# Kernel tuning notes

Hardware: AMD Instinct MI355X
Metric: run time of the kernel (lower is better)

Reference implementation:

```python
"""Hybrid decoder layer with parallel head groups (Hymba-style integration).

Each layer: adaLN(c)-modulated pre-RMSNorm -> ONE combined input projection whose
columns are partitioned into
  * MoBA block-sparse causal attention group (8 heads x 64, rotary): q, k, v, SiLU gate
  * Griffin RG-LRU group (8 block-diagonal channel groups x 64): x branch, SiLU gate
Each group output is RMS-normalised (Hymba-style branch normalisation), multiplied by its
SiLU gate, concatenated over head groups, and sent through ONE output projection; the
result is added to the residual stream scaled by the adaLN gate. A final RMSNorm closes
the trunk.

Inputs:  x (BATCH, SEQ, D_MODEL) float32, c (BATCH, D_MODEL) float32, per-layer weights.
Output:  (BATCH, SEQ, D_MODEL).
"""
import jax, jax.numpy as jnp
from jax import lax

D_MODEL = 1024
BATCH = 32
SEQ = 2048
DEPTH = 1

ATTN_HEADS = 8
HEAD_DIM = 64
ATTN_WIDTH = ATTN_HEADS * HEAD_DIM
LRU_WIDTH = D_MODEL - ATTN_WIDTH
LRU_BLOCKS = 8
LRU_BLOCK_DIM = LRU_WIDTH // LRU_BLOCKS
MIX_WIDTH = ATTN_WIDTH + LRU_WIDTH
IN_WIDTH = 4 * ATTN_WIDTH + 2 * LRU_WIDTH
MOBA_BLOCK = 256
MOBA_TOPK = 3
QUERY_CHUNK = 8
CONV_WIDTH = 4
LRU_C = 8.0
ROPE_THETA = 10000.0
EPS = 1e-6


def rmsnorm(x, gain):
    xf = x.astype(jnp.float32)
    y = xf * lax.rsqrt(jnp.mean(xf * xf, axis=-1, keepdims=True) + EPS)
    return (y * gain.astype(jnp.float32)).astype(x.dtype)


def rope_tables(seq_len):
    pos = jnp.arange(seq_len, dtype=jnp.float32)
    inv_freq = ROPE_THETA ** (-jnp.arange(0, HEAD_DIM, 2, dtype=jnp.float32) / HEAD_DIM)
    ang = pos[:, None] * inv_freq[None, :]
    return jnp.cos(ang), jnp.sin(ang)


def apply_rope(t, cos, sin):
    tf = t.astype(jnp.float32)
    t1, t2 = tf[..., : HEAD_DIM // 2], tf[..., HEAD_DIM // 2:]
    c, s = cos[None, :, None, :], sin[None, :, None, :]
    return jnp.concatenate([t1 * c - t2 * s, t2 * c + t1 * s], axis=-1).astype(t.dtype)


def moba_attention(q, k, v):
    """Causal MoBA attention. q, k, v: (B, S, H, Dh) -> (B, S, H, Dh)."""
    B, S, H, Dh = q.shape
    n_blk = -(-S // MOBA_BLOCK)
    s_pad = n_blk * MOBA_BLOCK
    pad = ((0, 0), (0, s_pad - S), (0, 0), (0, 0))
    q, k, v = [jnp.pad(t, pad).transpose(0, 2, 1, 3) for t in (q, k, v)]
    k_blk = k.reshape(B, H, n_blk, MOBA_BLOCK, Dh)
    v_blk = v.reshape(B, H, n_blk, MOBA_BLOCK, Dh)
    k_mean = jnp.mean(k_blk.astype(jnp.float32), axis=3).astype(q.dtype)

    q_blk_id = jnp.arange(s_pad) // MOBA_BLOCK
    gate = jnp.einsum('bhsd,bhnd->bhsn', q, k_mean).astype(jnp.float32)
    fully_past = jnp.arange(n_blk)[None, :] < q_blk_id[:, None]
    gate = jnp.where(fully_past, gate, -jnp.inf)
    k_eff = min(MOBA_TOPK, n_blk)
    _, sel_idx = lax.top_k(gate, k_eff)
    n_valid = jnp.minimum(q_blk_id, k_eff)
    sel_valid = jnp.arange(k_eff)[None, :] < n_valid[:, None]

    scale = Dh ** -0.5
    gather_blocks = jax.vmap(jax.vmap(lambda blocks, idx: blocks[idx]))

    def attend_chunk(ci):
        start = ci * QUERY_CHUNK
        q_c = lax.dynamic_slice_in_dim(q, start, QUERY_CHUNK, axis=2)
        idx_c = lax.dynamic_slice_in_dim(sel_idx, start, QUERY_CHUNK, axis=2)
        valid_c = lax.dynamic_slice_in_dim(sel_valid, start, QUERY_CHUNK, axis=0)
        blk_start = (start // MOBA_BLOCK) * MOBA_BLOCK
        k_own = lax.dynamic_slice_in_dim(k, blk_start, MOBA_BLOCK, axis=2)
        v_own = lax.dynamic_slice_in_dim(v, blk_start, MOBA_BLOCK, axis=2)
        qpos = start + jnp.arange(QUERY_CHUNK)
        kpos = blk_start + jnp.arange(MOBA_BLOCK)
        s_own = jnp.einsum('bhqd,bhkd->bhqk', q_c, k_own).astype(jnp.float32) * scale
        s_own = jnp.where(kpos[None, :] <= qpos[:, None], s_own, -jnp.inf)
        k_g = gather_blocks(k_blk, idx_c)
        v_g = gather_blocks(v_blk, idx_c)
        s_sel = jnp.einsum('bhqd,bhqjkd->bhqjk', q_c, k_g).astype(jnp.float32) * scale
        s_sel = jnp.where(valid_c[:, :, None], s_sel, -jnp.inf)
        s_sel = s_sel.reshape(B, H, QUERY_CHUNK, k_eff * MOBA_BLOCK)
        p = jax.nn.softmax(jnp.concatenate([s_own, s_sel], axis=-1), axis=-1).astype(v.dtype)
        p_own = p[..., :MOBA_BLOCK]
        p_sel = p[..., MOBA_BLOCK:].reshape(B, H, QUERY_CHUNK, k_eff, MOBA_BLOCK)
        return (jnp.einsum('bhqk,bhkd->bhqd', p_own, v_own)
                + jnp.einsum('bhqjk,bhqjkd->bhqd', p_sel, v_g))

    n_chunks = s_pad // QUERY_CHUNK
    out = lax.map(attend_chunk, jnp.arange(n_chunks))
    out = out.transpose(1, 0, 3, 2, 4).reshape(B, s_pad, H, Dh)
    return out[:, :S]


def causal_depthwise_conv(x, w, b):
    out = lax.conv_general_dilated(
        x, w[:, None, :], window_strides=(1,), padding=[(CONV_WIDTH - 1, 0)],
        dimension_numbers=('NWC', 'WIO', 'NWC'), feature_group_count=x.shape[-1])
    return out + b


def rg_lru(x, w_r, b_r, w_i, b_i, lam):
    """Griffin RG-LRU. x: (B,S,LRU_WIDTH) -> (B,S,LRU_WIDTH)."""
    B, S, W = x.shape
    xb = x.reshape(B, S, LRU_BLOCKS, LRU_BLOCK_DIM)
    r = jax.nn.sigmoid((jnp.einsum('bsgi,gij->bsgj', xb, w_r) + b_r).astype(jnp.float32)).reshape(B, S, W)
    i = jax.nn.sigmoid((jnp.einsum('bsgi,gij->bsgj', xb, w_i) + b_i).astype(jnp.float32)).reshape(B, S, W)
    log_a = -LRU_C * r * jax.nn.softplus(-lam.astype(jnp.float32))
    a = jnp.exp(log_a)
    norm = jnp.sqrt(-jnp.expm1(2.0 * log_a))
    u = norm * i * x.astype(jnp.float32)

    def combine(left, right):
        a1, b1 = left
        a2, b2 = right
        return a1 * a2, a2 * b1 + b2

    _, h = lax.associative_scan(combine, (a, u), axis=1)
    return h.astype(x.dtype)


def setup_inputs(seed: int = 0) -> dict:
    key = jax.random.key(seed)
    ks = jax.random.split(key, 20)
    f32 = jnp.float32
    nrm = lambda k, shape, s: jax.random.normal(k, shape, f32) * s
    u = jax.random.uniform(ks[13], (DEPTH, LRU_WIDTH), f32, 0.9, 0.999)
    a0 = u ** (1.0 / LRU_C)
    lru_lambda = jnp.log(a0) - jnp.log1p(-a0)
    return {
        "x": nrm(ks[0], (BATCH, SEQ, D_MODEL), 1.0),
        "c": nrm(ks[1], (BATCH, D_MODEL), 1.0),
        "w_mod": nrm(ks[2], (DEPTH, D_MODEL, 3 * D_MODEL), 0.5 * D_MODEL ** -0.5),
        "b_mod": nrm(ks[3], (DEPTH, 3 * D_MODEL), 0.01),
        "norm_gain": 1.0 + nrm(ks[4], (DEPTH, D_MODEL), 0.02),
        "w_in": nrm(ks[5], (DEPTH, D_MODEL, IN_WIDTH), D_MODEL ** -0.5),
        "conv_w": nrm(ks[6], (DEPTH, CONV_WIDTH, LRU_WIDTH), CONV_WIDTH ** -0.5),
        "conv_b": nrm(ks[7], (DEPTH, LRU_WIDTH), 0.01),
        "w_rgate": nrm(ks[8], (DEPTH, LRU_BLOCKS, LRU_BLOCK_DIM, LRU_BLOCK_DIM), LRU_BLOCK_DIM ** -0.5),
        "b_rgate": nrm(ks[9], (DEPTH, LRU_BLOCKS, LRU_BLOCK_DIM), 0.01),
        "w_igate": nrm(ks[10], (DEPTH, LRU_BLOCKS, LRU_BLOCK_DIM, LRU_BLOCK_DIM), LRU_BLOCK_DIM ** -0.5),
        "b_igate": nrm(ks[11], (DEPTH, LRU_BLOCKS, LRU_BLOCK_DIM), 0.01),
        "lru_lambda": lru_lambda,
        "attn_out_gain": 1.0 + nrm(ks[14], (DEPTH, ATTN_WIDTH), 0.02),
        "lru_out_gain": 1.0 + nrm(ks[15], (DEPTH, LRU_WIDTH), 0.02),
        "w_out": nrm(ks[16], (DEPTH, MIX_WIDTH, D_MODEL), MIX_WIDTH ** -0.5),
        "final_gain": 1.0 + nrm(ks[17], (D_MODEL,), 0.02),
    }


def reference(x, c, w_mod, b_mod, norm_gain, w_in, conv_w, conv_b, w_rgate, b_rgate,
              w_igate, b_igate, lru_lambda, attn_out_gain, lru_out_gain, w_out, final_gain):
    B, S, _ = x.shape
    cos, sin = rope_tables(S)
    c_act = jax.nn.silu(c)
    splits = [ATTN_WIDTH, 2 * ATTN_WIDTH, 3 * ATTN_WIDTH, 4 * ATTN_WIDTH, 4 * ATTN_WIDTH + LRU_WIDTH]
    for l in range(DEPTH):
        mod = c_act @ w_mod[l] + b_mod[l]
        shift, scale, gate = jnp.split(mod, 3, axis=-1)
        h = rmsnorm(x, norm_gain[l]) * (1.0 + scale[:, None, :]) + shift[:, None, :]
        proj = h @ w_in[l]
        q, k, v, z_attn, x_lru, z_lru = jnp.split(proj, splits, axis=-1)

        q = apply_rope(q.reshape(B, S, ATTN_HEADS, HEAD_DIM), cos, sin)
        k = apply_rope(k.reshape(B, S, ATTN_HEADS, HEAD_DIM), cos, sin)
        v = v.reshape(B, S, ATTN_HEADS, HEAD_DIM)
        attn = moba_attention(q, k, v).reshape(B, S, ATTN_WIDTH)
        y_attn = rmsnorm(attn, attn_out_gain[l]) * jax.nn.silu(z_attn)

        xc = causal_depthwise_conv(x_lru, conv_w[l], conv_b[l])
        rec = rg_lru(xc, w_rgate[l], b_rgate[l], w_igate[l], b_igate[l], lru_lambda[l])
        y_lru = rmsnorm(rec, lru_out_gain[l]) * jax.nn.silu(z_lru)

        y = jnp.concatenate([y_attn, y_lru], axis=-1) @ w_out[l]
        x = x + gate[:, None, :] * y
    return rmsnorm(x, final_gain)
```

## Files before the change

kernel.hip:

```cpp
#include <hip/hip_runtime.h>
#include <hip/hip_cooperative_groups.h>
#include <hip/hip_bf16.h>
#include <cstdio>
#include <cstdint>
#include <cmath>
namespace cg = cooperative_groups;
namespace pg8 {
#define PG8_LAS __attribute__((address_space(3)))
typedef unsigned short bf16_t;
typedef short bf16x8 __attribute__((ext_vector_type(8)));
typedef float f32x4 __attribute__((ext_vector_type(4)));
typedef unsigned u32x4 __attribute__((ext_vector_type(4)));
constexpr int BM = 256, BK = 64, HALF = 128, HTB = HALF * BK * 2  , STAGE_BYTES = 8 * HTB, NXCD = 8, WGM = 8;

__host__ __device__ __forceinline__ int lds_byte(int r, int c) { const int st = (r >> 4) * 2 + (c >> 5), rr = r & 15, cc = c & 31, ob = rr * 64 + cc * 2; return st * 1024 + (ob ^ (((ob >> 9) & 1) << 5)); }
__host__ __device__ __forceinline__ void stage_rc(int b, int& R, int& C) { const int st = b / 1024, sb = b % 1024, swz = sb ^ (((sb >> 9) & 1) << 5); R = (st >> 1) * 16 + swz / 64; C = (st & 1) * 32 + (swz % 64) / 2; }
__host__ __device__ __forceinline__ int perm32(int rho) { const int n = rho >> 4, i = rho & 15; return 8 * (i >> 2) + 4 * n + (i & 3); }

struct Unit { int pm, pn; };
struct Gemm { const bf16_t* A; const bf16_t* Bt; int M, N, K; };

struct StaticOrder {
    int nM, nN, nwg, G, c;
    __host__ __device__ void init(int M, int N, int G_, int c_) { nM = M / BM; nN = N / BM; nwg = nM * nN; G = G_; c = c_; }
// ... 397 lines not shown
          sg+=bf2f(qr[d0][0])*k0[0]+bf2f(qr[d0][1])*k0[1]+bf2f(qr[d0][2])*k0[2]+bf2f(qr[d0][3])*k0[3]+bf2f(qr[d0][4])*k1[0]+bf2f(qr[d0][5])*k1[1]+bf2f(qr[d0][6])*k1[2]+bf2f(qr[d0][7])*k1[3]; }
        sg+=__shfl_xor(sg,32); }
      gsc[n]=sg; }
    #pragma unroll
    for(int n=0;n<7;++n){ int rank=0;
      #pragma unroll
      for(int m2=0;m2<7;++m2){ if(m2!=n) rank+=((gsc[m2]>gsc[n])||(gsc[m2]==gsc[n]&&m2<n))?1:0; }
      if(n<qb&&rank<3) selbits|=(1u<<n); } }
  WAIT_BAR(3);
  qkt(pA0,pA1,Kbase,qr,negm,r32,hi);asm volatile("s_nop 15\n\ts_nop 7":"+v"(pA0),"+v"(pA1));CMASK(pA0,pA1,0);
  START(pA0,pA1);
  _Pragma("unroll") for(int r=0;r<16;++r)pA1[r]=__builtin_amdgcn_exp2f(pA1[r]);
  WAIT_BAR(0);
  DMA_K(3,0);DMA_V(1,SLOTB);
  ROT();
  kload8(kf,kp0+sl_cur);
  WAIT_BAR(2);
  s16x4 vlo[8],vhi[8]; u32x4 pw0,pw1,pw2,pw3;
  #define PKW(P,B) cvtpk_s(P[B],P[B+1])
  #define PAF(k) __builtin_bit_cast(bf16x8,pw##k)
  #define VFR(i) (bf16x8){vlo[i][0],vlo[i][1],vlo[i][2],vlo[i][3],vhi[i][0],vhi[i][1],vhi[i][2],vhi[i][3]}
  #define PIN(x) asm volatile("":"+v"(x))
  #define MX3(a,b,c) __builtin_fmaxf(__builtin_fmaxf((a),(b)),(c))
  #define GAPA(MF,A0,A1,A2,A3,W0,W1,PW) do{ MF; sacc+=A0; sacc+=A1; sacc+=A2; sacc+=A3; PIN(sacc); W0; W1; PIN(PW); SBAR(); }while(0)
  #define EX(v) __builtin_amdgcn_exp2f(v)
  #define GAPB(MF,X,B) do{ MF; X[B]=EX(X[B]); X[B+1]=EX(X[B+1]); X[B+2]=EX(X[B+2]); X[B+3]=EX(X[B+3]); PIN(X); SBAR(); }while(0)
  #define VRD(i) do{ vlo[i]=vtr(vp_+(((i)>>2)*4096+((i)&3)*1024)); vhi[i]=vtr(vp_+(((i)>>2)*4096+((i)&3)*1024+512)); }while(0)
  #define KRD(G,j) do{ if(G){ kload2(kf,kp0+sl_next,j); SBAR(); } }while(0)
  #define STEP(C0,C1,P0,P1,t,GK,GV,GL) do{ SBAR(); \
    const lds_cptr vp_=vp0+sl_prev; \
    VRD(0); SBAR(); float sacc=(P0[0]+P0[1]); \
    GAPA(C0=__builtin_amdgcn_mfma_f32_32x32x16_bf16(kf[0],qr[0],negm,0,0,0), P0[2],P0[3],P0[4],P0[5],     pw0[0]=PKW(P0,0), pw0[1]=PKW(P0,2), pw0); \
    VRD(4); SBAR(); GAPA(C1=__builtin_amdgcn_mfma_f32_32x32x16_bf16(kf[1],qr[0],negm,0,0,0), P0[6],P0[7],P0[8],P0[9],     pw0[2]=PKW(P0,4), pw0[3]=PKW(P0,6), pw0); \
    VRD(1); SBAR(); GAPA(C0=__builtin_amdgcn_mfma_f32_32x32x16_bf16(kf[2],qr[1],C0,0,0,0),   P0[10],P0[11],P0[12],P0[13], pw1[0]=PKW(P0,8), pw1[1]=PKW(P0,10), pw1); \
    VRD(5); SBAR(); GAPA(C1=__builtin_amdgcn_mfma_f32_32x32x16_bf16(kf[3],qr[1],C1,0,0,0),   P0[14],P0[15],P1[0],P1[1],   pw1[2]=PKW(P0,12),pw1[3]=PKW(P0,14), pw1); \
    VRD(2); SBAR(); GAPA(C0=__builtin_amdgcn_mfma_f32_32x32x16_bf16(kf[4],qr[2],C0,0,0,0),   P1[2],P1[3],P1[4],P1[5],     pw2[0]=PKW(P1,0), pw2[1]=PKW(P1,2), pw2); \
    VRD(6); SBAR(); GAPA(C1=__builtin_amdgcn_mfma_f32_32x32x16_bf16(kf[5],qr[2],C1,0,0,0),   P1[6],P1[7],P1[8],P1[9],     pw2[2]=PKW(P1,4), pw2[3]=PKW(P1,6), pw2); \
    VRD(3); SBAR(); GAPA(C0=__builtin_amdgcn_mfma_f32_32x32x16_bf16(kf[6],qr[3],C0,0,0,0),   P1[10],P1[11],P1[12],P1[13], pw3[0]=PKW(P1,8), pw3[1]=PKW(P1,10), pw3); \
    VRD(7); SBAR(); GAPA(C1=__builtin_amdgcn_mfma_f32_32x32x16_bf16(kf[7],qr[3],C1,0,0,0),   P1[14],P1[15],0.f,0.f,       pw3[2]=PKW(P1,12),pw3[3]=PKW(P1,14), pw3); \
    l_reg+=sacc; \
    if(GK){DMA_K((t)+3,sl_cur);} if(GV){DMA_V((t)+1,sl_next);} \
    CMASK(C0,C1,t); \
    if((t)>=4){ const bool off_=(((selbits>>((((t)-4)>>2)&7))&1u)==0u); _Pragma("unroll") for(int r=0;r<16;++r){C0[r]=off_?-INFINITY:C0[r];C1[r]=off_?-INFINITY:C1[r];} } \
    { float a=MX3(C0[0],C0[1],C1[0]),b=MX3(C0[2],C0[3],C1[1]); a=MX3(a,C1[2],C1[3]); \
      _Pragma("unroll") for(int r=4;r<16;r+=4){a=MX3(a,C0[r],C0[r+1]);b=MX3(b,C0[r+2],C0[r+3]);a=MX3(a,C1[r],C1[r+1]);b=MX3(b,C1[r+2],C1[r+3]);} \
      float rm=__builtin_fmaxf(a,b); { auto rr=__builtin_amdgcn_permlane32_swap(__float_as_uint(rm),__float_as_uint(rm),false,false); rm=__builtin_fmaxf(__uint_as_float(rr[0]),__uint_as_float(rr[1])); } \
      resc=false; \
      if(__builtin_expect(__any(rm>(float)THRL),0)){ const float dl=__builtin_fmaxf(rm,0.f); mhat+=dl; \
        _Pragma("unroll") for(int r=0;r<16;++r){C0[r]-=dl;C1[r]-=dl;} \
        _Pragma("unroll") for(int r=0;r<16;++r)negm[r]=-mhat; asm volatile("":"+v"(negm)); \
        const float f=__builtin_amdgcn_exp2f(-dl); l_reg*=f; if(hi==0)wsf[r32]=f; resc=true; } } \
    SBAR(); \
    GAPB(o[0]=__builtin_amdgcn_mfma_f32_32x32x16_bf16(PAF(0),VFR(0),o[0],0,0,0), C0,0); \
    GAPB(o[1]=__builtin_amdgcn_mfma_f32_32x32x16_bf16(PAF(0),VFR(4),o[1],0,0,0), C0,4); \
    KRD(GL,0); GAPB(o[0]=__builtin_amdgcn_mfma_f32_32x32x16_bf16(PAF(1),VFR(1),o[0],0,0,0), C0,8); \
    KRD(GL,1); GAPB(o[1]=__builtin_amdgcn_mfma_f32_32x32x16_bf16(PAF(1),VFR(5),o[1],0,0,0), C0,12); \
    KRD(GL,2); GAPB(o[0]=__builtin_amdgcn_mfma_f32_32x32x16_bf16(PAF(2),VFR(2),o[0],0,0,0), C1,0); \
    KRD(GL,3); GAPB(o[1]=__builtin_amdgcn_mfma_f32_32x32x16_bf16(PAF(2),VFR(6),o[1],0,0,0), C1,4); \
    GAPB(o[0]=__builtin_amdgcn_mfma_f32_32x32x16_bf16(PAF(3),VFR(3),o[0],0,0,0), C1,8); \
    GAPB(o[1]=__builtin_amdgcn_mfma_f32_32x32x16_bf16(PAF(3),VFR(7),o[1],0,0,0), C1,12); \
    }while(0)
  int t=1;
  #undef CMASK
  #define CMASK(P0,P1,t) do{ if((t)<4)cmask(P0,P1,(t),qrel,hi);}while(0)
  for(;t+5<NT;t+=2){
    STEP(pB0,pB1,pA0,pA1,t,true,true,true);     WAIT_BAR(2); RESC(); ROT();
    STEP(pA0,pA1,pB0,pB1,t+1,true,true,true);   WAIT_BAR(2); RESC(); ROT();
  }
  #undef CMASK
  #define CMASK(P0,P1,t) do{ if((t)<4)cmask(P0,P1,(t),qrel,hi);}while(0)
  #define ENDW(tt) do{ if((tt)+3<NT){WAIT_BAR(2);} else if((tt)+2<NT){WAIT_BAR(1);} else {WAIT_BAR(0);} }while(0)
  for(;t+1<NT;t+=2){
    STEP(pB0,pB1,pA0,pA1,t,(t+3<NT),(t+1<NT),(t+1<NT));       ENDW(t);   RESC(); ROT();
    STEP(pA0,pA1,pB0,pB1,t+1,(t+4<NT),(t+2<NT),(t+2<NT));     ENDW(t+1); RESC(); ROT();
  }
  STEP(pB0,pB1,pA0,pA1,NT-1,false,false,false); RESC();
  { float sacc=pB0[0]+pB0[1]; _Pragma("unroll") for(int r=2;r<16;++r)sacc+=pB0[r]; _Pragma("unroll") for(int r=0;r<16;++r)sacc+=pB1[r]; l_reg+=sacc;
    pw0=(u32x4){PKW(pB0,0),PKW(pB0,2),PKW(pB0,4),PKW(pB0,6)};pw1=(u32x4){PKW(pB0,8),PKW(pB0,10),PKW(pB0,12),PKW(pB0,14)};pw2=(u32x4){PKW(pB1,0),PKW(pB1,2),PKW(pB1,4),PKW(pB1,6)};pw3=(u32x4){PKW(pB1,8),PKW(pB1,10),PKW(pB1,12),PKW(pB1,14)};
    SBAR(); pv(o,vb0+sl_cur,PAF(0),PAF(1),PAF(2),PAF(3)); }
  #undef PKW
  #undef PAF
  #undef VFR
  #undef PIN
  #undef MX3
  #undef GAPA
  #undef GAPB
  #undef EX
  #undef VRD
  #undef KRD
  #undef STEP
  #undef ENDW
  {auto rr=__builtin_amdgcn_permlane32_swap(__float_as_uint(l_reg),__float_as_uint(l_reg),false,false);l_reg=__uint_as_float(rr[0])+__uint_as_float(rr[1]);}
  int hi_e=hi,r32_e=r32; asm volatile("":"+v"(hi_e),"+v"(r32_e));
  if(hi_e==0)wsf[32+r32_e]=l_reg;asm volatile("s_waitcnt lgkmcnt(0)":::"memory");
  float rli[16];
  #pragma unroll
  for(int r=0;r<16;++r)rli[r]=__builtin_amdgcn_rcpf(wsf[32+crow(r,hi_e)]);
  const long grow0=rowbase+q0+wid*QBLK;
  { bf16*stg=(bf16*)(shm+LDS_OST)+wid*2048;
    #pragma unroll
    for(int r=0;r<16;++r){const int orow=crow(r,hi_e);
      #pragma unroll
      for(int d0=0;d0<2;++d0)stg[orow*64+d0*32+r32_e]=__float2bfloat16(o[d0][r]*rli[r]);}
    asm volatile("s_waitcnt lgkmcnt(0)":::"memory");
    #pragma unroll
    for(int i=0;i<4;++i){int lane_e=lane; asm volatile("":"+v"(lane_e)); const int row=i*8+(lane_e>>3),ch=lane_e&7; const bf16x8 v=*(const bf16x8*)(stg+row*64+ch*8); const long grow=grow0+row;
      const bf16x8 gv=*(const bf16x8*)(G+grow*DM+h*D+ch*8); float yv[8]; float ss=0.f;
      #pragma unroll
      for(int e=0;e<8;++e){const float ov=bf2f(v[e]); ss+=ov*ov; yv[e]=ov*bf2f(gv[e]);}
      ss+=__shfl_xor(ss,1); ss+=__shfl_xor(ss,2); ss+=__shfl_xor(ss,4);
      u32x4 w; w.x=cvtpk_s(yv[0],yv[1]); w.y=cvtpk_s(yv[2],yv[3]); w.z=cvtpk_s(yv[4],yv[5]); w.w=cvtpk_s(yv[6],yv[7]);
      ATTN_STORE16(Y+grow*1024+h*D+ch*8,w); if(ch==0)ssA[grow*8+h]=ss; } }
  asm volatile("s_waitcnt lgkmcnt(0)\n\ts_barrier":::"memory");
  #undef DMA_K
  #undef PHYS
  #undef DMA_V
  #undef CMASK
  #undef START
  #undef RESC
  #undef ROT
}
constexpr int ATTN_LDS_BYTES=LDS_BYTES;
struct AttnTensors { const bf16* Q; const bf16* K; const bf16* V; const bf16* G; bf16* Y; float* ssA; const float* kms; };
struct AttnUnit { int bh; int qb; };
struct StaticOrder {
  int vcu;
  __device__ __forceinline__ explicit StaticOrder(int v):vcu(v){}
  __device__ __forceinline__ bool next(int i,AttnUnit&u)const{ if(i>=8)return false; u.bh=vcu; u.qb=7-i; return true; }
  __device__ __forceinline__ void a_ready(const AttnUnit&)const{}
  __device__ __forceinline__ void done(const AttnUnit&)const{}
};
template<class Sched,int THRL=8> __device__ __forceinline__ void attn_phase(char*lds,const AttnTensors&T,const Sched&S){
  AttnUnit u;
  for(int i=0;S.next(i,u);++i){ S.a_ready(u); attn_unit<THRL>(u.bh/NHEAD,u.bh%NHEAD,u.qb,T.Q,T.K,T.V,T.G,T.Y,T.ssA,T.kms,lds); S.done(u); }
}
#undef SBAR
#undef WAIT_BAR
}
#define LAS __attribute__((address_space(3)))
typedef unsigned short bf16;
typedef unsigned v4u __attribute__((ext_vector_type(4)));
typedef float f32x4 __attribute__((ext_vector_type(4)));
typedef short bf16x8 __attribute__((ext_vector_type(8)));
constexpr int NWAVES = 8;
constexpr int NB = 32, SEQL = 2048, DMODEL = 1024, MROWS = NB * SEQL, NIN = 3072, AW = 512;
constexpr float EPSN = 1e-6f;
constexpr size_t MiB = 1u << 20;
constexpr size_t WS_KMS = 0, CTL_ZERO_BYTES = 1 * MiB;
constexpr size_t WS_WIN = 2 * MiB, WS_WOUT = 8 * MiB, WS_MOD = 10 * MiB, WS_ROPE = 11 * MiB, WS_SSA = 12 * MiB, WS_SSL = 14 * MiB, WS_SSX = 16 * MiB;
constexpr size_t WS_XN = 32 * MiB;
constexpr size_t WS_SEC = 160 * MiB, SEC_BYTES = 64 * MiB;
constexpr size_t WS_END = WS_SEC + 6 * SEC_BYTES;
constexpr int RING_BYTES = 131072, LDS_BYTES = 147456;

__device__ __forceinline__ unsigned f2bf(float f) { unsigned u = __builtin_bit_cast(unsigned, f); return (u + 0x7fffu + ((u >> 16) & 1u)) >> 16; }
__device__ __forceinline__ unsigned pk2(float lo, float hi) { return f2bf(lo) | (f2bf(hi) << 16); }
__device__ __forceinline__ float bfu2f(unsigned short v) { return __uint_as_float(((unsigned)v) << 16); }
__device__ __forceinline__ float wave_sum(float v) {
#pragma unroll
    for (int o = 1; o < 64; o <<= 1) v += __shfl_xor(v, o);
    return v;
}
__device__ __forceinline__ void p0_transpose_item(const float* W, int K, int N, bf16* WT, bool qkperm, LAS float* scr, int item, int lane) {
    const int nblk = N / 32, kb = item / nblk, nb = item % nblk, k0 = 64 * kb, n0 = 32 * nb;
#pragma unroll 8
    for (int i = 0; i < 32; ++i) { const int kk = 2 * i + (lane >> 5); scr[kk * 33 + (lane & 31)] = W[(size_t)(k0 + kk) * N + n0 + (lane & 31)]; }
    asm volatile("s_waitcnt lgkmcnt(0)" ::: "memory");
    const int c = lane & 7;
#pragma unroll
    for (int j = 0; j < 4; ++j) { const int n = (lane >> 3) + 8 * j; const LAS float* s = scr + (8 * c) * 33 + n;
        v4u o; o.x = pk2(s[0 * 33], s[1 * 33]); o.y = pk2(s[2 * 33], s[3 * 33]); o.z = pk2(s[4 * 33], s[5 * 33]); o.w = pk2(s[6 * 33], s[7 * 33]);
        int nsrc = n0 + n, ndst = nsrc;
        if (qkperm && nsrc < 1024) { const int d = nsrc & 63; ndst = (nsrc & ~63) + 32 * ((d >> 4) & 1) + 8 * ((d >> 2) & 3) + 4 * (d >> 5) + (d & 3); }
        *(v4u*)(WT + (size_t)ndst * K + k0 + 8 * c) = o; }
    asm volatile("s_waitcnt lgkmcnt(0)" ::: "memory");
}

namespace lru_body {
constexpr int T = 64;
constexpr int XS_OFF = 0, XCF_OFF = 17408, XCB_OFF = XCF_OFF + 16384, A_OFF = XCB_OFF + 9216, U_OFF = A_OFF + 16384, CAR_OFF = U_OFF + 16384, LRU_LDS = CAR_OFF + 4096;
static_assert(LRU_LDS <= RING_BYTES, "lru lds");
__device__ __forceinline__ void lru_unit(LAS unsigned char* lds, int b, int g, const bf16* XL, const bf16* ZL, bf16* Y, float* ssL,
                                         const float* conv_w, const float* conv_b, const float* w_r, const float* b_r, const float* w_i, const float* b_i, const float* lam) {
    int tid_l = threadIdx.x; asm volatile("" : "+v"(tid_l));
    const int tid = tid_l, lane = tid & 63, wid = __builtin_amdgcn_readfirstlane(tid >> 6);
    LAS float* XS = (LAS float*)(lds + XS_OFF); LAS float* XCF = (LAS float*)(lds + XCF_OFF); LAS unsigned short* XCB = (LAS unsigned short*)(lds + XCB_OFF);
    LAS float* AS = (LAS float*)(lds + A_OFF); LAS float* US = (LAS float*)(lds + U_OFF); LAS float* CAR = (LAS float*)(lds + CAR_OFF);
    const int ct = tid >> 3, cc8 = (tid & 7) * 8;
    float cw[4][8], cb[8];
#pragma unroll
    for (int e = 0; e < 8; ++e) { cb[e] = conv_b[g * 64 + cc8 + e];
#pragma unroll
        for (int j = 0; j < 4; ++j) cw[j][e] = conv_w[j * 512 + g * 64 + cc8 + e]; }
    const int fr = lane & 15, fq = lane >> 4, cgp = wid & 3, rh = wid >> 2;
    bf16x8 wrf[2], wif[2];
#pragma unroll
    for (int ks = 0; ks < 2; ++ks)
#pragma unroll
        for (int j = 0; j < 8; ++j) { const size_t wi = ((size_t)g * 64 + 32 * ks + 8 * fq + j) * 64 + 16 * cgp + fr;
            wrf[ks][j] = (short)f2bf(w_r[wi]); wif[ks][j] = (short)f2bf(w_i[wi]); }
    const int ch0 = 16 * cgp + 4 * fq;
    float brr[4], bii[4], spc[4];
#pragma unroll
    for (int r = 0; r < 4; ++r) { brr[r] = b_r[g * 64 + ch0 + r]; bii[r] = b_i[g * 64 + ch0 + r]; spc[r] = -8.0f * log1pf(expf(-lam[g * 64 + ch0 + r])); }
    const int sch = lane, sub = wid;
    float hc = 0.f;
    const size_t rowb = (size_t)b * SEQL;
    const int lr = tid >> 3, lc8 = (tid & 7) * 8;
    v4u px0, px1 = (v4u){0u, 0u, 0u, 0u};
    { const int tok = lr - 3; px0 = (v4u){0u, 0u, 0u, 0u}; if (tok >= 0) px0 = *(const v4u*)(XL + (rowb + tok) * 512 + g * 64 + lc8);
      if (tid < 24) px1 = *(const v4u*)(XL + (rowb + 61 + lr) * 512 + g * 64 + lc8); }
    for (int c = 0; c < SEQL / T; ++c) {
        const int t0 = c * T;
        { LAS float* d = XS + lr * 64 + lc8;
          d[0] = bfu2f(px0.x & 0xffff); d[1] = bfu2f(px0.x >> 16); d[2] = bfu2f(px0.y & 0xffff); d[3] = bfu2f(px0.y >> 16);
          d[4] = bfu2f(px0.z & 0xffff); d[5] = bfu2f(px0.z >> 16); d[6] = bfu2f(px0.w & 0xffff); d[7] = bfu2f(px0.w >> 16);
          if (tid < 24) { LAS float* d2 = XS + (64 + lr) * 64 + lc8;
            d2[0] = bfu2f(px1.x & 0xffff); d2[1] = bfu2f(px1.x >> 16); d2[2] = bfu2f(px1.y & 0xffff); d2[3] = bfu2f(px1.y >> 16);
            d2[4] = bfu2f(px1.z & 0xffff); d2[5] = bfu2f(px1.z >> 16); d2[6] = bfu2f(px1.w & 0xffff); d2[7] = bfu2f(px1.w >> 16); } }
        __syncthreads();
        if (c + 1 < SEQL / T) { const size_t tok = rowb + t0 + T - 3 + lr; px0 = *(const v4u*)(XL + tok * 512 + g * 64 + lc8);
            if (tid < 24) px1 = *(const v4u*)(XL + (tok + 64) * 512 + g * 64 + lc8); }
        const v4u pg = *(const v4u*)(ZL + (rowb + t0 + ct) * 512 + g * 64 + cc8);
        { float xc[8];
#pragma unroll
          for (int e = 0; e < 8; ++e) xc[e] = cb[e];
#pragma unroll
          for (int j = 0; j < 4; ++j) { const f32x4 a0 = *(const LAS f32x4*)(XS + (ct + j) * 64 + cc8), a1 = *(const LAS f32x4*)(XS + (ct + j) * 64 + cc8 + 4);
#pragma unroll
              for (int e = 0; e < 4; ++e) { xc[e] += cw[j][e] * a0[e]; xc[4 + e] += cw[j][4 + e] * a1[e]; } }
          *(LAS f32x4*)(XCF + ct * 64 + cc8) = (f32x4){xc[0], xc[1], xc[2], xc[3]}; *(LAS f32x4*)(XCF + ct * 64 + cc8 + 4) = (f32x4){xc[4], xc[5], xc[6], xc[7]};
          v4u o; o.x = pk2(xc[0], xc[1]); o.y = pk2(xc[2], xc[3]); o.z = pk2(xc[4], xc[5]); o.w = pk2(xc[6], xc[7]);
          *(LAS v4u*)(XCB + ct * 72 + cc8) = o; }
        __syncthreads();
#pragma unroll
        for (int tt = 0; tt < 2; ++tt) {
            const int tok = 32 * rh + 16 * tt + fr;
            f32x4 dr = (f32x4){0.f, 0.f, 0.f, 0.f}, di = (f32x4){0.f, 0.f, 0.f, 0.f};
#pragma unroll
            for (int ks = 0; ks < 2; ++ks) { const bf16x8 xf = *(const LAS bf16x8*)(XCB + tok * 72 + 32 * ks + 8 * fq);
                dr = __builtin_amdgcn_mfma_f32_16x16x32_bf16(wrf[ks], xf, dr, 0, 0, 0); di = __builtin_amdgcn_mfma_f32_16x16x32_bf16(wif[ks], xf, di, 0, 0, 0); }
            const f32x4 xv = *(const LAS f32x4*)(XCF + tok * 64 + ch0);
            f32x4 av, uv;
#pragma unroll
            for (int r = 0; r < 4; ++r) { const float rg = 1.0f / (1.0f + __expf(-(dr[r] + brr[r]))), ig = 1.0f / (1.0f + __expf(-(di[r] + bii[r])));
                const float la = rg * spc[r]; av[r] = __expf(la); uv[r] = sqrtf(-expm1f(2.0f * la)) * ig * xv[r]; }
            *(LAS f32x4*)(AS + tok * 64 + ch0) = av; *(LAS f32x4*)(US + tok * 64 + ch0) = uv;
        }
        __syncthreads();
        float a8[8], u8[8]; float P = 1.f, H = 0.f;
#pragma unroll
        for (int i = 0; i < 8; ++i) { a8[i] = AS[(8 * sub + i) * 64 + sch]; u8[i] = US[(8 * sub + i) * 64 + sch]; H = a8[i] * H + u8[i]; P *= a8[i]; }
        CAR[sub * 64 + sch] = P; CAR[512 + sub * 64 + sch] = H;
        __syncthreads();
        { float h = hc, hin = hc;
#pragma unroll
          for (int s = 0; s < 8; ++s) { const float Ps = CAR[s * 64 + sch], Hs = CAR[512 + s * 64 + sch]; if (s == sub) hin = h; h = Ps * h + Hs; }
          hc = h; h = hin;
#pragma unroll
          for (int i = 0; i < 8; ++i) { h = a8[i] * h + u8[i]; US[(8 * sub + i) * 64 + sch] = h; } }
        __syncthreads();
        { const f32x4 r0 = *(const LAS f32x4*)(US + ct * 64 + cc8), r1 = *(const LAS f32x4*)(US + ct * 64 + cc8 + 4);
          float ss = (r0[0] * r0[0] + r0[1] * r0[1]) + (r0[2] * r0[2] + r0[3] * r0[3]) + (r1[0] * r1[0] + r1[1] * r1[1]) + (r1[2] * r1[2] + r1[3] * r1[3]);
          ss += __shfl_xor(ss, 1); ss += __shfl_xor(ss, 2); ss += __shfl_xor(ss, 4);
          v4u o; o.x = pk2(r0[0] * bfu2f(pg.x & 0xffff), r0[1] * bfu2f(pg.x >> 16)); o.y = pk2(r0[2] * bfu2f(pg.y & 0xffff), r0[3] * bfu2f(pg.y >> 16));
          o.z = pk2(r1[0] * bfu2f(pg.z & 0xffff), r1[1] * bfu2f(pg.z >> 16)); o.w = pk2(r1[2] * bfu2f(pg.w & 0xffff), r1[3] * bfu2f(pg.w >> 16));
          const size_t row = rowb + t0 + ct;
          *(v4u*)(Y + row * 1024 + 512 + g * 64 + cc8) = o;
          if ((tid & 7) == 0) ssL[row * 8 + g] = ss; }
    }
    __syncthreads();
}
}

struct Args { const float* in[17]; float* out; unsigned char* ws; };
__global__ void __launch_bounds__(NWAVES * 64, 2) hymba_fwd(Args args) {
    extern __shared__ __attribute__((aligned(16))) unsigned char lds_raw[];
    cg::grid_group grid = cg::this_grid();
    LAS unsigned char* lds = (LAS unsigned char*)lds_raw;
    const int tid = threadIdx.x, lane = tid & 63, wave = __builtin_amdgcn_readfirstlane(tid >> 6);
    const int G = gridDim.x, bx = blockIdx.x;
    unsigned char* ws = args.ws;
    const float* x = args.in[0]; const float* cin = args.in[1]; const float* w_mod = args.in[2]; const float* b_mod = args.in[3]; const float* norm_gain = args.in[4];
    const float* w_in = args.in[5]; const float* conv_w = args.in[6]; const float* conv_b = args.in[7]; const float* w_rg = args.in[8]; const float* b_rg = args.in[9];
    const float* w_ig = args.in[10]; const float* b_ig = args.in[11]; const float* lam = args.in[12]; const float* gA = args.in[13]; const float* gL = args.in[14];
    const float* w_out = args.in[15]; const float* final_gain = args.in[16];
    float* out = args.out;
    float* KMS = (float*)(ws + WS_KMS); bf16* WIN = (bf16*)(ws + WS_WIN); bf16* WOUT = (bf16*)(ws + WS_WOUT); float* MOD = (float*)(ws + WS_MOD);
    float* ROPEC = (float*)(ws + WS_ROPE); float* ROPES = ROPEC + 2048 * 32; float* SSA = (float*)(ws + WS_SSA); float* SSL = (float*)(ws + WS_SSL); float* SSX = (float*)(ws + WS_SSX);
    bf16* XN = (bf16*)(ws + WS_XN); bf16* Y = XN; bf16* SEC = (bf16*)(ws + WS_SEC);
    bf16* QB_ = SEC; bf16* KB_ = SEC + 1 * (SEC_BYTES / 2); bf16* VB_ = SEC + 2 * (SEC_BYTES / 2); bf16* ZA_ = SEC + 3 * (SEC_BYTES / 2); bf16* XL_ = SEC + 4 * (SEC_BYTES / 2); bf16* ZL_ = SEC + 5 * (SEC_BYTES / 2);
    const int gw = bx * NWAVES + wave, NGW = G * NWAVES;

    {
        LAS float* scr = (LAS float*)(lds + wave * 16384);
        constexpr int I_IN = (DMODEL / 64) * (NIN / 32), I_OUT = (DMODEL / 64) * (DMODEL / 32);
        for (int it = gw; it < I_IN + I_OUT; it += NGW) {
            if (it < I_IN) p0_transpose_item(w_in, DMODEL, NIN, WIN, true, scr, it, lane);
            else p0_transpose_item(w_out, DMODEL, DMODEL, WOUT, false, scr, it - I_IN, lane);
        }
        for (int e = bx * 512 + tid; e < 2048 * 32; e += G * 512) {
            const int pos = e >> 5, i = e & 31;
            const float invf = (float)exp2(-(double)(2 * i) / 64.0 * 13.287712379549449);
            const float ang = (float)pos * invf;
            double a = (double)ang; const double n2 = rint(a * 0.15915494309189535); a = (a - n2 * 6.283185307179586) - n2 * 2.4492935982947064e-16;
            double a2 = a * a, sc = 1.0, cc = 1.0, ts = 1.0, tc = 1.0;
            for (int k = 1; k <= 15; ++k) { tc = -tc * a2 / (double)((2 * k - 1) * (2 * k)); ts = -ts * a2 / (double)((2 * k) * (2 * k + 1)); cc += tc; sc += ts; }
            ROPEC[e] = (float)cc; ROPES[e] = (float)(sc * a);
        }
        __syncthreads();
        if (bx < 48) {
            LAS float* cs = (LAS float*)lds;
            for (int idx = tid; idx < 32768; idx += 512) { const int bb = idx >> 10, k = idx & 1023; const float v = cin[idx]; cs[k * 32 + bb] = v / (1.0f + expf(-v)); }
            __syncthreads();
            const int n = bx * 64 + lane;
            float acc[32];
#pragma unroll
            for (int i = 0; i < 32; ++i) acc[i] = 0.f;
            for (int k = wave * 128; k < wave * 128 + 128; ++k) {
                const float w = w_mod[(size_t)k * 3072 + n];
#pragma unroll
                for (int b4 = 0; b4 < 8; ++b4) { const f32x4 cv = *(const LAS f32x4*)(cs + k * 32 + 4 * b4);
                    acc[4 * b4 + 0] += w * cv[0]; acc[4 * b4 + 1] += w * cv[1]; acc[4 * b4 + 2] += w * cv[2]; acc[4 * b4 + 3] += w * cv[3]; }
            }
            __syncthreads();
            LAS float* red = (LAS float*)lds;
#pragma unroll
            for (int i = 0; i < 32; ++i) red[(wave * 32 + i) * 64 + lane] = acc[i];
            __syncthreads();
            for (int o = tid; o < 2048; o += 512) { const int bb = o >> 6, col = o & 63; float s = b_mod[bx * 64 + col];
#pragma unroll
                for (int kg = 0; kg < 8; ++kg) s += red[(kg * 32 + bb) * 64 + col];
                MOD[bb * 3072 + bx * 64 + col] = s; }
            __syncthreads();
        }
    }
    grid.sync();
    for (int gwi = gw; gwi < MROWS / 32; gwi += NGW) {
        const int bb = gwi >> 6;
        f32x4 ca[4], cbv[4];
#pragma unroll
        for (int j = 0; j < 4; ++j) { const int col = 4 * lane + 256 * j; const f32x4 gn = *(const f32x4*)(norm_gain + col), sc = *(const f32x4*)(MOD + bb * 3072 + 1024 + col);
            ca[j] = gn * (sc + 1.0f); cbv[j] = *(const f32x4*)(MOD + bb * 3072 + col); }
        for (int r = 0; r < 32; ++r) {
            const size_t row = (size_t)gwi * 32 + r; const f32x4* xr = (const f32x4*)(x + row * 1024) + lane;
            f32x4 v[4]; float s = 0.f;
#pragma unroll
            for (int j = 0; j < 4; ++j) { v[j] = xr[64 * j]; s += (v[j][0] * v[j][0] + v[j][1] * v[j][1]) + (v[j][2] * v[j][2] + v[j][3] * v[j][3]); }
            const float rinv = 1.0f / sqrtf(wave_sum(s) * (1.0f / 1024.0f) + EPSN);
            unsigned long long* o8 = (unsigned long long*)(XN + row * 1024) + lane;
#pragma unroll
            for (int j = 0; j < 4; ++j) { const f32x4 hh = v[j] * rinv * ca[j] + cbv[j];
                o8[64 * j] = (unsigned long long)pk2(hh[0], hh[1]) | ((unsigned long long)pk2(hh[2], hh[3]) << 32); }
        }
    }
    grid.sync();
    {
        pg8::Gemm g{XN, WIN, MROWS, NIN, DMODEL}; pg8::StaticOrder S; S.init(MROWS, NIN, G, bx);
        pg8::EpiIn E{SEC, SEC_BYTES / 2, ROPEC, ROPES, KMS, gA, gL};
#ifndef SKIP_P1
        pg8::gemm_phase<pg8::EpiIn, pg8::StaticOrder, PG8_ALIGN, PG8_SP2>(lds, g, S, E);
#endif
    }
    grid.sync();
    {
        const int vcu = (G % 8 == 0) ? (bx % 8) * (G / 8) + bx / 8 : bx;
        for (int uu = vcu; uu < 256; uu += G) {
#ifndef SKIP_LRU
            lru_body::lru_unit(lds, uu >> 3, uu & 7, XL_, ZL_, Y, SSL, conv_w, conv_b, w_rg, b_rg, w_ig, b_ig, lam);
#endif
        }
        const attn_body::AttnTensors AT{(const attn_body::bf16*)QB_, (const attn_body::bf16*)KB_, (const attn_body::bf16*)VB_, (const attn_body::bf16*)ZA_, (attn_body::bf16*)Y, SSA, KMS};
        for (int uu = vcu; uu < 256; uu += G) {
            const attn_body::StaticOrder S(uu);
#ifndef SKIP_ATT
            attn_body::attn_phase<attn_body::StaticOrder>((char*)lds_raw, AT, S);
#endif
        }
    }
    grid.sync();
    {
        pg8::Gemm g{Y, WOUT, MROWS, DMODEL, DMODEL}; pg8::StaticOrder S; S.init(MROWS, DMODEL, G, bx);
        pg8::EpiOut E{x, out, MOD + 2048, SSA, SSL, SSX};
#ifndef SKIP_P3
        pg8::gemm_phase<pg8::EpiOut, pg8::StaticOrder, PG8_ALIGN, PG8_SP2>(lds, g, S, E);
#endif
    }
    grid.sync();
    for (int gwi = gw; gwi < MROWS / 32; gwi += NGW) {
        f32x4 fg[4];
#pragma unroll
        for (int j = 0; j < 4; ++j) fg[j] = *(const f32x4*)(final_gain + 4 * lane + 256 * j);
        for (int r = 0; r < 32; ++r) {
            const size_t row = (size_t)gwi * 32 + r; f32x4* xr = (f32x4*)(out + row * 1024) + lane;
            const f32x4* sp = (const f32x4*)(SSX + row * 16); const f32x4 s0 = sp[0], s1 = sp[1], s2 = sp[2], s3 = sp[3];
            const float ss = (((s0[0] + s0[1]) + (s0[2] + s0[3])) + ((s1[0] + s1[1]) + (s1[2] + s1[3]))) + (((s2[0] + s2[1]) + (s2[2] + s2[3])) + ((s3[0] + s3[1]) + (s3[2] + s3[3])));
            const float rinv = 1.0f / sqrtf(ss * (1.0f / 1024.0f) + EPSN);
#pragma unroll
            for (int j = 0; j < 4; ++j) { const f32x4 v = xr[64 * j]; xr[64 * j] = v * rinv * fg[j]; }
        }
    }
}

extern "C" void kernel_launch(void* const* d_in, const int* in_sizes, int n_in, void* d_out, int out_size, void* d_ws, size_t ws_size, hipStream_t stream) {
    static int grid = 0;
    if (grid == 0) {
        if (n_in != 17 || out_size != MROWS * DMODEL || ws_size < WS_END) { fprintf(stderr, "kernel_launch: unexpected shapes (n_in %d out %d ws %zu)\n", n_in, out_size, ws_size); grid = -1; return; }
        int dev = 0, cus = 0, per_cu = 0;
        if (hipGetDevice(&dev) != hipSuccess || hipDeviceGetAttribute(&cus, hipDeviceAttributeMultiprocessorCount, dev) != hipSuccess) { grid = -1; return; }
        if (hipFuncSetAttribute((const void*)hymba_fwd, hipFuncAttributeMaxDynamicSharedMemorySize, LDS_BYTES) != hipSuccess) { fprintf(stderr, "kernel_launch: hipFuncSetAttribute failed\n"); grid = -1; return; }
        if (hipOccupancyMaxActiveBlocksPerMultiprocessor(&per_cu, (const void*)hymba_fwd, NWAVES * 64, LDS_BYTES) != hipSuccess || per_cu < 1) { fprintf(stderr, "kernel_launch: occupancy query says %d\n", per_cu); per_cu = 1; }
        (void)hipGetLastError();
        grid = cus;
        if (grid > 256) grid = 256;
    }
    if (grid < 0) return;
    (void)hipMemsetAsync((char*)d_ws + WS_KMS, 0, CTL_ZERO_BYTES, stream);
    Args a{};
    for (int i = 0; i < 17; ++i) a.in[i] = (const float*)d_in[i];
    a.out = (float*)d_out; a.ws = (unsigned char*)d_ws;
    void* params[] = {&a};
    hipError_t e = hipLaunchCooperativeKernel((const void*)hymba_fwd, dim3(grid), dim3(NWAVES * 64), params, LDS_BYTES, stream);
    if (e != hipSuccess) fprintf(stderr, "kernel_launch: cooperative launch failed: %s (grid %d)\n", hipGetErrorString(e), grid);
}
```

Before: 1.451 ms.

## Replace cooperative grid syncs with hierarchical per-XCD atomic barrier

```diff
diff --git a/kernel.hip b/kernel.hip
--- a/kernel.hip
+++ b/kernel.hip
@@ -573,6 +573,7 @@
 constexpr size_t WS_SEC = 160 * MiB, SEC_BYTES = 64 * MiB;
 constexpr size_t WS_END = WS_SEC + 6 * SEC_BYTES;
 constexpr int RING_BYTES = 131072, LDS_BYTES = 147456;
+constexpr size_t WS_BAR = 768 * 1024;
 
 __device__ __forceinline__ unsigned f2bf(float f) { unsigned u = __builtin_bit_cast(unsigned, f); return (u + 0x7fffu + ((u >> 16) & 1u)) >> 16; }
 __device__ __forceinline__ unsigned pk2(float lo, float hi) { return f2bf(lo) | (f2bf(hi) << 16); }
@@ -595,6 +596,74 @@
         if (qkperm && nsrc < 1024) { const int d = nsrc & 63; ndst = (nsrc & ~63) + 32 * ((d >> 4) & 1) + 8 * ((d >> 2) & 3) + 4 * (d >> 5) + (d & 3); }
         *(v4u*)(WT + (size_t)ndst * K + k0 + 8 * c) = o; }
     asm volatile("s_waitcnt lgkmcnt(0)" ::: "memory");
+}
+
+#define XB_TMO      128
+#define XB_XCNT(j)  (256  + 64 * (j))
+#define XB_XSUB(j)  (1280 + 64 * (j))
+#define XB_XGEN(j)  (2304 + 64 * (j))
+#define XB_TOP      3328
+#define XB_TOPGEN   3392
+#define XCD_BAR_WORDS 3456
+#define XB_SPIN_CAP (1u << 18)
+
+__device__ __forceinline__ unsigned xb_ld(unsigned* p)              { return __hip_atomic_load(p, __ATOMIC_RELAXED, __HIP_MEMORY_SCOPE_AGENT); }
+__device__ __forceinline__ unsigned xb_add(unsigned* p, unsigned v) { return __hip_atomic_fetch_add(p, v, __ATOMIC_RELAXED, __HIP_MEMORY_SCOPE_AGENT); }
+__device__ __forceinline__ unsigned xb_xcc_id() { return (unsigned)__builtin_amdgcn_s_getreg((3 << 11) | 20) & 0xFu; }
+#define XB_SPIN(cond, bar) do { unsigned _sp = 0; while (cond) { __builtin_amdgcn_s_sleep(1); \
+    if ((++_sp & 255u) == 0u) { if (xb_ld(&(bar)[XB_TMO])) break; if (_sp > XB_SPIN_CAP) { atomicAdd(&(bar)[XB_TMO], 1u); break; } } } } while (0)
+
+struct XcdBarrier {
+    unsigned* bar; unsigned x;
+    volatile LAS unsigned* st;
+};
+
+__device__ __forceinline__ XcdBarrier xcd_barrier_post(unsigned* bar, volatile LAS unsigned* st) {
+    XcdBarrier b; b.bar = bar; b.x = xb_xcc_id(); b.st = st;
+    if (threadIdx.x == 0) (void)xb_add(&bar[XB_XCNT(b.x)], 1u);
+    return b;
+}
+__device__ __forceinline__ void xcd_barrier_complete(unsigned* bar, unsigned x, unsigned& nloc, unsigned& nx) {
+    const unsigned G = gridDim.x * gridDim.y * gridDim.z;
+    unsigned sum, cnt, mine, sp = 0u;
+    for (;;) {
+        sum = 0u; cnt = 0u; mine = 0u;
+#pragma unroll
+        for (unsigned j = 0; j < 16; ++j) { const unsigned c = xb_ld(&bar[XB_XCNT(j)]); sum += c; cnt += (c > 0u) ? 1u : 0u; mine = (j == x) ? c : mine; }
+        if (sum == G) break;
+        __builtin_amdgcn_s_sleep(1);
+        if ((++sp & 255u) == 0u) { if (xb_ld(&bar[XB_TMO])) break; if (sp > XB_SPIN_CAP) { atomicAdd(&bar[XB_TMO], 1u); break; } }
+    }
+    nloc = mine > 0u ? mine : 1u; nx = cnt > 0u ? cnt : 1u;
+}
+
+__device__ __forceinline__ void xcd_barrier(const XcdBarrier& b) {
+    asm volatile("s_waitcnt vmcnt(0)" ::: "memory");
+    __syncthreads();
+    if (threadIdx.x == 0) {
+        unsigned* bar = b.bar;
+        __builtin_amdgcn_s_waitcnt(0);
+        unsigned nloc = b.st[0], nx = b.st[1];
+        if (nloc == 0u) { xcd_barrier_complete(bar, b.x, nloc, nx); b.st[0] = nloc; b.st[1] = nx; }
+        const unsigned old = xb_add(&bar[XB_XSUB(b.x)], 1u);
+        const unsigned gen = old / nloc;
+        if (old + 1u == (gen + 1u) * nloc) {
+            __builtin_amdgcn_fence(__ATOMIC_RELEASE, "agent");
+            asm volatile("s_waitcnt vmcnt(0)" ::: "memory");
+            const unsigned og = xb_add(&bar[XB_TOP], 1u);
+            const unsigned tg = og / nx;
+            if (og + 1u == (tg + 1u) * nx) xb_add(&bar[XB_TOPGEN], 1u);
+            else XB_SPIN(xb_ld(&bar[XB_TOPGEN]) == tg, bar);
+            __builtin_amdgcn_fence(__ATOMIC_ACQUIRE, "agent");
+            xb_add(&bar[XB_XGEN(b.x)], 1u);
+            asm volatile("s_waitcnt vmcnt(0)" ::: "memory");
+        } else {
+            XB_SPIN(xb_ld(&bar[XB_XGEN(b.x)]) == gen, bar);
+            __builtin_amdgcn_fence(__ATOMIC_ACQUIRE, "agent");
+            asm volatile("s_waitcnt vmcnt(0)" ::: "memory");
+        }
+    }
+    __syncthreads();
 }
 
 namespace lru_body {
@@ -694,6 +763,24 @@
 }
 }
 
+#ifndef REP_P0
+#define REP_P0 1
+#endif
+#ifndef REP_XN
+#define REP_XN 1
+#endif
+#ifndef REP_P1
+#define REP_P1 1
+#endif
+#ifndef REP_LRU
+#define REP_LRU 1
+#endif
+#ifndef REP_ATT
+#define REP_ATT 1
+#endif
+#ifndef REP_P3
+#define REP_P3 1
+#endif
 struct Args { const float* in[17]; float* out; unsigned char* ws; };
 __global__ void __launch_bounds__(NWAVES * 64, 2) hymba_fwd(Args args) {
     extern __shared__ __attribute__((aligned(16))) unsigned char lds_raw[];
@@ -712,8 +799,11 @@
     bf16* XN = (bf16*)(ws + WS_XN); bf16* Y = XN; bf16* SEC = (bf16*)(ws + WS_SEC);
     bf16* QB_ = SEC; bf16* KB_ = SEC + 1 * (SEC_BYTES / 2); bf16* VB_ = SEC + 2 * (SEC_BYTES / 2); bf16* ZA_ = SEC + 3 * (SEC_BYTES / 2); bf16* XL_ = SEC + 4 * (SEC_BYTES / 2); bf16* ZL_ = SEC + 5 * (SEC_BYTES / 2);
     const int gw = bx * NWAVES + wave, NGW = G * NWAVES;
-
-    {
+    for (int u = tid; u < (LDS_BYTES - RING_BYTES) / 4; u += NWAVES * 64) ((LAS unsigned*)(lds + RING_BYTES))[u] = 0u;
+    __syncthreads();
+    XcdBarrier bar = xcd_barrier_post((unsigned*)(ws + WS_BAR), (volatile LAS unsigned*)(lds + RING_BYTES + 320) + 8);
+
+    for (int rep_ = 0; rep_ < REP_P0; ++rep_) {
         LAS float* scr = (LAS float*)(lds + wave * 16384);
         constexpr int I_IN = (DMODEL / 64) * (NIN / 32), I_OUT = (DMODEL / 64) * (DMODEL / 32);
         for (int it = gw; it < I_IN + I_OUT; it += NGW) {
@@ -757,6 +847,7 @@
         }
     }
     grid.sync();
+    for (int rep_ = 0; rep_ < REP_XN; ++rep_)
     for (int gwi = gw; gwi < MROWS / 32; gwi += NGW) {
         const int bb = gwi >> 6;
         f32x4 ca[4], cbv[4];
@@ -775,23 +866,25 @@
                 o8[64 * j] = (unsigned long long)pk2(hh[0], hh[1]) | ((unsigned long long)pk2(hh[2], hh[3]) << 32); }
         }
     }
-    grid.sync();
-    {
+    xcd_barrier(bar);
+    for (int rep_ = 0; rep_ < REP_P1; ++rep_) {
         pg8::Gemm g{XN, WIN, MROWS, NIN, DMODEL}; pg8::StaticOrder S; S.init(MROWS, NIN, G, bx);
         pg8::EpiIn E{SEC, SEC_BYTES / 2, ROPEC, ROPES, KMS, gA, gL};
 #ifndef SKIP_P1
         pg8::gemm_phase<pg8::EpiIn, pg8::StaticOrder, PG8_ALIGN, PG8_SP2>(lds, g, S, E);
 #endif
     }
-    grid.sync();
+    xcd_barrier(bar);
     {
         const int vcu = (G % 8 == 0) ? (bx % 8) * (G / 8) + bx / 8 : bx;
+        for (int rep_ = 0; rep_ < REP_LRU; ++rep_)
         for (int uu = vcu; uu < 256; uu += G) {
 #ifndef SKIP_LRU
             lru_body::lru_unit(lds, uu >> 3, uu & 7, XL_, ZL_, Y, SSL, conv_w, conv_b, w_rg, b_rg, w_ig, b_ig, lam);
 #endif
         }
         const attn_body::AttnTensors AT{(const attn_body::bf16*)QB_, (const attn_body::bf16*)KB_, (const attn_body::bf16*)VB_, (const attn_body::bf16*)ZA_, (attn_body::bf16*)Y, SSA, KMS};
+        for (int rep_ = 0; rep_ < REP_ATT; ++rep_)
         for (int uu = vcu; uu < 256; uu += G) {
             const attn_body::StaticOrder S(uu);
 #ifndef SKIP_ATT
@@ -799,15 +892,15 @@
 #endif
         }
     }
-    grid.sync();
-    {
+    xcd_barrier(bar);
+    for (int rep_ = 0; rep_ < REP_P3; ++rep_) {
         pg8::Gemm g{Y, WOUT, MROWS, DMODEL, DMODEL}; pg8::StaticOrder S; S.init(MROWS, DMODEL, G, bx);
         pg8::EpiOut E{x, out, MOD + 2048, SSA, SSL, SSX};
 #ifndef SKIP_P3
         pg8::gemm_phase<pg8::EpiOut, pg8::StaticOrder, PG8_ALIGN, PG8_SP2>(lds, g, S, E);
 #endif
     }
-    grid.sync();
+    xcd_barrier(bar);
     for (int gwi = gw; gwi < MROWS / 32; gwi += NGW) {
         f32x4 fg[4];
 #pragma unroll
```

Measured after the change: 1.337 ms. 7.9% less time.
